# Performance work log

Hardware: AMD Instinct MI355X
Metric: run time of the kernel (lower is better)

## Reference

```python
"""One inference step of a hybrid diffusion / flow-matching backbone (2 layers), shared weights.

Layer pattern (DEPTH layers, single mixer sub-layer each, adaLN-modulated pre-RMSNorm, gated residual):
  even layers: [multi-scale pooling mixer A (4 channel groups, windows 2/4/8/16) || 2-D neighbourhood
               attention B (8 heads, 8x16 clamped grid window + learned 2-D relative bias, plus all
               context keys in one softmax)], one combined input projection, one output projection.
  odd layers:  [short gated conv mixer C (width-3 depthwise) || Conformer conv module D (GLU, width-31
               depthwise, LayerNorm, swish)], one combined input projection, one output projection.
  Every branch carries a SiLU gate path of its own width (Mamba-block widening) instead of an FFN.
  Context tokens are an un-noised prefix: same weights, modulated by c_ctx, read only context tokens.

Inputs:
  x_prompt (BATCH, SEQ, D_MODEL)            context tokens of new requests (group i)
  x_sample (DEC_BATCH, DEC_SEQ, D_MODEL)    noisy latent tokens on a (DEC_SEQ//GRID_W, GRID_W) grid (group ii)
  cache_k, cache_v (DEC_BATCH, N_EVEN, N_HEADS_B, PAST_LEN, HEAD_DIM_B)  cached context keys/values
  c (DEC_BATCH, D_MODEL) conditioning vectors; c_ctx (D_MODEL,) learned context modulation vector
  followed by the weights.
Outputs (tuple):
  y_prompt  (BATCH, SEQ, D_MODEL)
  y_sample  (DEC_BATCH, DEC_SEQ, D_MODEL)
  new_cache_k (BATCH, N_EVEN, N_HEADS_B, SEQ, HEAD_DIM_B)
  new_cache_v (BATCH, N_EVEN, N_HEADS_B, SEQ, HEAD_DIM_B)
"""
import jax, jax.numpy as jnp
from jax import lax

D_MODEL = 1024
BATCH = 16
SEQ = 256
DEPTH = 2
DEC_BATCH = 2
DEC_SEQ = 1024
PAST_LEN = 256

GRID_W = 64
W_A = D_MODEL // 2
N_POOL_GROUPS = 4
POOL_GROUP = W_A // N_POOL_GROUPS
POOL_HALF = (1, 2, 4, 8)
N_HEADS_B = 8
HEAD_DIM_B = (D_MODEL // 2) // N_HEADS_B
W_B = N_HEADS_B * HEAD_DIM_B
WIN_H = 8
WIN_W = 16
W_C = D_MODEL // 2
W_D = D_MODEL // 2
CONV_C = 3
CONV_D = 31
N_EVEN = (DEPTH + 1) // 2
N_ODD = DEPTH // 2
IN_EVEN = 2 * W_A + 4 * W_B
IN_ODD = 4 * W_C + 3 * W_D
EPS = 1e-6


def rmsnorm(x, g):
    xf = x.astype(jnp.float32)
    y = xf * lax.rsqrt(jnp.mean(xf * xf, axis=-1, keepdims=True) + EPS)
    return (y * g.astype(jnp.float32)).astype(x.dtype)


def layernorm(x, g, b):
    xf = x.astype(jnp.float32)
    mu = jnp.mean(xf, axis=-1, keepdims=True)
    var = jnp.mean(jnp.square(xf - mu), axis=-1, keepdims=True)
    y = (xf - mu) * lax.rsqrt(var + EPS)
    return (y * g.astype(jnp.float32) + b.astype(jnp.float32)).astype(x.dtype)


def modulated_norm(x, cond, norm_g, w_mod, b_mod):
    m = jax.nn.silu(cond) @ w_mod + b_mod
    shift, scale, gate = jnp.split(m, 3, axis=-1)
    return rmsnorm(x, norm_g) * (1 + scale) + shift, gate


def depthwise_conv(x, w, width):
    return lax.conv_general_dilated(x, w[:, None, :], window_strides=(1,),
                                    padding=[(width // 2, width // 2)],
                                    dimension_numbers=('NWC', 'WIO', 'NWC'),
                                    feature_group_count=x.shape[-1])


def pool_mixer(u, w_pool, pool_scale):
    bsz, t, _ = u.shape
    uf = u.astype(jnp.float32).reshape(bsz, t, N_POOL_GROUPS, POOL_GROUP)
    cs = jnp.concatenate([jnp.zeros((bsz, 1, N_POOL_GROUPS, POOL_GROUP), jnp.float32),
                          jnp.cumsum(uf, axis=1)], axis=1)
    pos = jnp.arange(t)[:, None]
    half = jnp.array(POOL_HALF, dtype=jnp.int32)[None, :]
    lo = jnp.clip(pos - half, 0, t)
    hi = jnp.clip(pos + half, 0, t)
    gidx = jnp.arange(N_POOL_GROUPS)[None, :]
    win_sum = cs[:, hi, gidx] - cs[:, lo, gidx]
    mean = win_sum / (hi - lo).astype(jnp.float32)[None, :, :, None]
    p = (mean - uf).astype(u.dtype)
    y = jnp.einsum('btgc,gcd->btgd', p, w_pool).reshape(bsz, t, W_A)
    return y * pool_scale


def context_attention(q, k, v):
    bsz, l = q.shape[:2]
    s = jnp.einsum('bqhd,bkhd->bhqk', q, k).astype(jnp.float32) * (HEAD_DIM_B ** -0.5)
    p = jax.nn.softmax(s, axis=-1).astype(v.dtype)
    return jnp.einsum('bhqk,bkhd->bqhd', p, v).reshape(bsz, l, W_B)


def neighbourhood_attention(q, k, v, kc, vc, rpb):
    bsz, t = q.shape[:2]
    rows = t // GRID_W
    kh = min(WIN_H, rows)
    kw = min(WIN_W, GRID_W)
    qg = q.reshape(bsz, rows, GRID_W, N_HEADS_B, HEAD_DIM_B)
    kg = k.reshape(bsz, rows, GRID_W, N_HEADS_B, HEAD_DIM_B)
    vg = v.reshape(bsz, rows, GRID_W, N_HEADS_B, HEAD_DIM_B)
    r = jnp.arange(rows)
    row_idx = jnp.clip(r - kh // 2, 0, rows - kh)[:, None] + jnp.arange(kh)[None, :]
    k_band = kg[:, row_idx]
    v_band = vg[:, row_idx]
    col = jnp.arange(GRID_W)
    col_start = jnp.clip(col - kw // 2, 0, GRID_W - kw)
    col_ok = (col[None, :] >= col_start[:, None]) & (col[None, :] < col_start[:, None] + kw)
    dr = row_idx - r[:, None] + (WIN_H - 1)
    dc = jnp.clip(col[None, :] - col[:, None], -(WIN_W - 1), WIN_W - 1) + (WIN_W - 1)
    bias = rpb[:, dr[:, None, :, None], dc[None, :, None, :]].astype(jnp.float32)
    scale = HEAD_DIM_B ** -0.5
    s_loc = jnp.einsum('brqhd,brkwhd->bhrqkw', qg, k_band).astype(jnp.float32) * scale + bias
    s_loc = jnp.where(col_ok[:, None, :], s_loc, -jnp.inf)
    s_ctx = jnp.einsum('brqhd,bhld->bhrql', qg, kc).astype(jnp.float32) * scale
    n_loc = kh * GRID_W
    s = jnp.concatenate([s_loc.reshape(bsz, N_HEADS_B, rows, GRID_W, n_loc), s_ctx], axis=-1)
    p = jax.nn.softmax(s, axis=-1).astype(v.dtype)
    p_loc = p[..., :n_loc].reshape(bsz, N_HEADS_B, rows, GRID_W, kh, GRID_W)
    p_ctx = p[..., n_loc:]
    o = (jnp.einsum('bhrqkw,brkwhd->brqhd', p_loc, v_band)
         + jnp.einsum('bhrql,bhld->brqhd', p_ctx, vc))
    return o.reshape(bsz, t, W_B)


def even_layer(x, cond, ctx_kv, norm_g, w_mod, b_mod, w_in, w_pool, pool_scale, rpb, w_out):
    bsz, t, _ = x.shape
    h, gate = modulated_norm(x, cond, norm_g, w_mod, b_mod)
    proj = h @ w_in
    u_a, g_a, q, k, v, g_b = jnp.split(
        proj, [W_A, 2 * W_A, 2 * W_A + W_B, 2 * W_A + 2 * W_B, 2 * W_A + 3 * W_B], axis=-1)
    q = q.reshape(bsz, t, N_HEADS_B, HEAD_DIM_B)
    k = k.reshape(bsz, t, N_HEADS_B, HEAD_DIM_B)
    v = v.reshape(bsz, t, N_HEADS_B, HEAD_DIM_B)
    a_out = pool_mixer(u_a, w_pool, pool_scale) * jax.nn.silu(g_a)
    if ctx_kv is None:
        att = context_attention(q, k, v)
        kv = (k.transpose(0, 2, 1, 3), v.transpose(0, 2, 1, 3))
    else:
        att = neighbourhood_attention(q, k, v, ctx_kv[0], ctx_kv[1], rpb)
        kv = None
    b_out = att * jax.nn.silu(g_b)
    y = jnp.concatenate([a_out, b_out], axis=-1) @ w_out
    return x + gate * y, kv


def odd_layer(x, cond, norm_g, w_mod, b_mod, w_in, conv_c, conv_d, conv_d_b, ln_g, ln_b, w_out):
    h, gate = modulated_norm(x, cond, norm_g, w_mod, b_mod)
    proj = h @ w_in
    b_c, c_c, x_c, g_c, a_d, b_d, g_d = jnp.split(
        proj, [W_C, 2 * W_C, 3 * W_C, 4 * W_C, 4 * W_C + W_D, 4 * W_C + 2 * W_D], axis=-1)
    c_out = b_c * depthwise_conv(c_c * x_c, conv_c, CONV_C) * jax.nn.silu(g_c)
    z = depthwise_conv(a_d * jax.nn.sigmoid(b_d), conv_d, CONV_D) + conv_d_b
    z = jax.nn.silu(layernorm(z, ln_g, ln_b))
    d_out = z * jax.nn.silu(g_d)
    y = jnp.concatenate([c_out, d_out], axis=-1) @ w_out
    return x + gate * y


def setup_inputs(seed: int = 0) -> dict:
    key = jax.random.key(seed)
    ks = jax.random.split(key, 24)
    nrm = lambda k, s: jax.random.normal(k, s, jnp.float32)
    D = D_MODEL
    return {
        "x_prompt": nrm(ks[0], (BATCH, SEQ, D)),
        "x_sample": nrm(ks[1], (DEC_BATCH, DEC_SEQ, D)),
        "cache_k": nrm(ks[2], (DEC_BATCH, N_EVEN, N_HEADS_B, PAST_LEN, HEAD_DIM_B)),
        "cache_v": nrm(ks[3], (DEC_BATCH, N_EVEN, N_HEADS_B, PAST_LEN, HEAD_DIM_B)),
        "c": nrm(ks[4], (DEC_BATCH, D)),
        "c_ctx": nrm(ks[5], (D,)),
        "norm_g": 1.0 + 0.02 * nrm(ks[6], (DEPTH, D)),
        "w_mod": 0.5 * D ** -0.5 * nrm(ks[7], (DEPTH, D, 3 * D)),
        "b_mod": 0.02 * nrm(ks[8], (DEPTH, 3 * D)),
        "w_in_even": D ** -0.5 * nrm(ks[9], (N_EVEN, D, IN_EVEN)),
        "w_pool": POOL_GROUP ** -0.5 * nrm(ks[10], (N_EVEN, N_POOL_GROUPS, POOL_GROUP, POOL_GROUP)),
        "pool_scale": 1.0 + 0.1 * nrm(ks[11], (N_EVEN, W_A)),
        "rpb": 0.1 * nrm(ks[12], (N_EVEN, N_HEADS_B, 2 * WIN_H - 1, 2 * WIN_W - 1)),
        "w_out_even": (W_A + W_B) ** -0.5 * nrm(ks[13], (N_EVEN, W_A + W_B, D)),
        "w_in_odd": D ** -0.5 * nrm(ks[14], (N_ODD, D, IN_ODD)),
        "conv_c": CONV_C ** -0.5 * nrm(ks[15], (N_ODD, CONV_C, W_C)),
        "conv_d": CONV_D ** -0.5 * nrm(ks[16], (N_ODD, CONV_D, W_D)),
        "conv_d_b": 0.02 * nrm(ks[17], (N_ODD, W_D)),
        "ln_g": 1.0 + 0.02 * nrm(ks[18], (N_ODD, W_D)),
        "ln_b": 0.02 * nrm(ks[19], (N_ODD, W_D)),
        "w_out_odd": (W_C + W_D) ** -0.5 * nrm(ks[20], (N_ODD, W_C + W_D, D)),
        "final_g": 1.0 + 0.02 * nrm(ks[21], (D,)),
    }


def reference(x_prompt, x_sample, cache_k, cache_v, c, c_ctx, norm_g, w_mod, b_mod,
              w_in_even, w_pool, pool_scale, rpb, w_out_even, w_in_odd, conv_c, conv_d,
              conv_d_b, ln_g, ln_b, w_out_odd, final_g):
    cond_ctx = c_ctx[None, None, :]
    cond_lat = c[:, None, :]
    xp, xs = x_prompt, x_sample
    new_k, new_v = [], []
    for layer in range(DEPTH):
        i = layer // 2
        common = (norm_g[layer], w_mod[layer], b_mod[layer])
        if layer % 2 == 0:
            ew = (w_in_even[i], w_pool[i], pool_scale[i], rpb[i], w_out_even[i])
            xp, kv = even_layer(xp, cond_ctx, None, *common, *ew)
            new_k.append(kv[0])
            new_v.append(kv[1])
            xs, _ = even_layer(xs, cond_lat, (cache_k[:, i], cache_v[:, i]), *common, *ew)
        else:
            ow = (w_in_odd[i], conv_c[i], conv_d[i], conv_d_b[i], ln_g[i], ln_b[i], w_out_odd[i])
            xp = odd_layer(xp, cond_ctx, *common, *ow)
            xs = odd_layer(xs, cond_lat, *common, *ow)
    y_prompt = rmsnorm(xp, final_g)
    y_sample = rmsnorm(xs, final_g)
    new_cache_k = jnp.stack(new_k, axis=1)
    new_cache_v = jnp.stack(new_v, axis=1)
    return (y_prompt, y_sample, new_cache_k, new_cache_v)
```

## Files before the change

### kernel.hip

```cpp
#include <hip/hip_runtime.h>
#include <hip/hip_cooperative_groups.h>
#include <cstdio>
namespace cg = cooperative_groups;

#define PROBE_REPEAT 0x00
#define PROBE_SYNC2 0
#ifndef MULTI_LAUNCH
#define MULTI_LAUNCH 0
#endif

typedef unsigned short u16;
using bf16x8 = __attribute__((ext_vector_type(8))) short;
using f32x4 = __attribute__((ext_vector_type(4))) float;
using u32x4 = __attribute__((ext_vector_type(4))) unsigned;
using u32x2 = __attribute__((ext_vector_type(2))) unsigned;

constexpr int D = 1024;
constexpr int NP = 4096;
constexpr int NS = 2048;
constexpr int NTOK = NP + NS;
constexpr int IN_E = 3072;
constexpr int IN_O = 3584;
constexpr int NTHR = 256;
constexpr int SMEM_BYTES = 64 * 1024;

struct P {
  const float *x_prompt, *x_sample, *cache_k, *cache_v, *c, *c_ctx, *norm_g, *w_mod, *b_mod, *w_in_even, *w_pool,
      *pool_scale, *rpb, *w_out_even, *w_in_odd, *conv_c, *conv_d, *conv_d_b, *ln_g, *ln_b, *w_out_odd, *final_g;
  float* out;
  float* mod;
  u16 *wt_in_even, *wt_out_even, *wt_in_odd, *wt_out_odd, *wpt;
  u16 *h, *proj, *cat;
  u16 *kcb, *vcb;
  float *rowss;
  float *bias1;
  float* x1;
  unsigned* bar;
  unsigned long long use_cg;
};

typedef __bf16 hbf2 __attribute__((ext_vector_type(2)));
typedef float hf2 __attribute__((ext_vector_type(2)));
__device__ __forceinline__ unsigned pack2(float a, float b) {
  const hf2 v = {a, b};
  return __builtin_bit_cast(unsigned, __builtin_convertvector(v, hbf2));
}
__device__ __forceinline__ u16 f2bf(float f) { return (u16)(pack2(f, 0.f) & 0xffffu); }
__device__ __forceinline__ float bf2f(u16 h) { return __uint_as_float(((unsigned)h) << 16); }
using nf4 = __attribute__((ext_vector_type(4))) float;
__device__ __forceinline__ float4 ld_nt(const float* p) {
  const nf4 v = __builtin_nontemporal_load(reinterpret_cast<const nf4*>(p));
  return make_float4(v.x, v.y, v.z, v.w);
}
__device__ __forceinline__ void st_nt(float* p, float4 v) {
  nf4 q; q.x = v.x; q.y = v.y; q.z = v.z; q.w = v.w;
  __builtin_nontemporal_store(q, reinterpret_cast<nf4*>(p));
}
__device__ __forceinline__ float bflo(unsigned u) { return __uint_as_float(u << 16); }
__device__ __forceinline__ float bfhi(unsigned u) { return __uint_as_float(u & 0xffff0000u); }
__device__ __forceinline__ float silu_f(float x) { return x * __builtin_amdgcn_rcpf(1.f + __expf(-x)); }
__device__ __forceinline__ float sigmoid_f(float x) { return __builtin_amdgcn_rcpf(1.f + __expf(-x)); }
__device__ __forceinline__ float wave_sum(float v) {
#pragma unroll
  for (int o = 32; o >= 1; o >>= 1) v += __shfl_xor(v, o);
  return v;
}
__device__ __forceinline__ int cond_of_token(int tok) { return tok < NP ? 0 : 1 + ((tok - NP) >> 10); }

__device__ void mod_unit(const P& p, int u, float* sm) {
  const int layer = u / 96, cg32 = u % 96;
  const int tid = threadIdx.x;
  float* sc = sm;
  float* red = sm + 3 * 1024;
  __syncthreads();
#pragma unroll
  for (int q = 0; q < 12; ++q) {
    const int i = tid + q * NTHR;
    const int cv = i >> 10, k = i & 1023;
    const float v = (cv == 0) ? p.c_ctx[k] : p.c[(cv - 1) * 1024 + k];
    sc[i] = silu_f(v);
  }
  __syncthreads();
  const int cq = tid & 7, ks = tid >> 3;
  const float* W = p.w_mod + (size_t)layer * 1024 * 3072 + cg32 * 32 + cq * 4;
  float a[3][4] = {};
#pragma unroll 8
  for (int i = 0; i < 32; ++i) {
    int k = ks * 32 + i;
    const nf4 wq = __builtin_nontemporal_load(reinterpret_cast<const nf4*>(W + (size_t)k * 3072));
    float4 w = make_float4(wq.x, wq.y, wq.z, wq.w);
#pragma unroll
    for (int cv = 0; cv < 3; ++cv) {
      float s = sc[cv * 1024 + k];
      a[cv][0] += s * w.x; a[cv][1] += s * w.y; a[cv][2] += s * w.z; a[cv][3] += s * w.w;
    }
  }
#pragma unroll
  for (int cv = 0; cv < 3; ++cv)
#pragma unroll
    for (int j = 0; j < 4; ++j) {
      float v = a[cv][j];
      v += __shfl_xor(v, 8); v += __shfl_xor(v, 16); v += __shfl_xor(v, 32);
      a[cv][j] = v;
    }
  const int lane = tid & 63, wid = tid >> 6;
  if (lane < 8) {
#pragma unroll
    for (int cv = 0; cv < 3; ++cv)
#pragma unroll
      for (int j = 0; j < 4; ++j) red[wid * 96 + cv * 32 + lane * 4 + j] = a[cv][j];
  }
  __syncthreads();
  if (tid < 96) {
    int cv = tid >> 5, col = tid & 31;
    float v = red[tid] + red[96 + tid] + red[192 + tid] + red[288 + tid];
    int n = cg32 * 32 + col;
    v += p.b_mod[layer * 3072 + n];
    p.mod[(layer * 3 + cv) * 3072 + n] = v;
  }
}

__device__ __forceinline__ int perm_row_general(int s) {
  const int tile = s >> 7, c = s & 127, wc = c >> 6, q = c & 63;
  const int n = ((q >> 5) << 1) | ((q >> 2) & 1), i = (((q >> 3) & 3) << 2) | (q & 3);
  return tile * 128 + wc * 64 + n * 16 + i;
}
__device__ __forceinline__ int perm_row_odd(int s) {
  if (s >= 3072) return perm_row_general(s);
  const int region = s >> 9, ch = s & 511;
  const int type = (region == 0 || region == 3) ? 0 : (region <= 2 ? 1 : 2);
  const int member = (region == 0 || region == 1 || region == 4) ? 0 : 1;
  const int chunk = ch >> 6, wc = (ch >> 5) & 1, cw = ch & 31;
  const int n = member * 2 + ((cw >> 2) & 1), i = ((cw >> 3) << 2) | (cw & 3);
  return (type * 8 + chunk) * 128 + wc * 64 + n * 16 + i;
}
template <int MODE>
__device__ void transpose_tile(const float* __restrict__ src, u16* __restrict__ dst, int K, int N, int t, float* sm) {
  const int tid = threadIdx.x;
  const int ntn = N >> 6;
  const int k0 = (t / ntn) * 64, n0 = (t % ntn) * 64;
  __syncthreads();
  {
    const int r = tid >> 4, c4 = tid & 15;
#pragma unroll
    for (int i = 0; i < 4; ++i) {
      int k = r + 16 * i;
      const nf4 vq = __builtin_nontemporal_load(reinterpret_cast<const nf4*>(src + (size_t)(k0 + k) * N + n0 + c4 * 4));
      float4 v = make_float4(vq.x, vq.y, vq.z, vq.w);
      float* d = sm + k * 65 + c4 * 4;
      d[0] = v.x; d[1] = v.y; d[2] = v.z; d[3] = v.w;
    }
  }
  __syncthreads();
  {
    const int kc = tid & 7, nl = tid >> 3;
#pragma unroll
    for (int i = 0; i < 2; ++i) {
      int n = nl + 32 * i;
      float v[8];
#pragma unroll
      for (int j = 0; j < 8; ++j) v[j] = sm[(kc * 8 + j) * 65 + n];
      u32x4 o;
      o.x = pack2(v[0], v[1]); o.y = pack2(v[2], v[3]); o.z = pack2(v[4], v[5]); o.w = pack2(v[6], v[7]);
      const int drow = MODE == 0 ? (n0 + n) : (MODE == 1 ? perm_row_general(n0 + n) : perm_row_odd(n0 + n));
      *reinterpret_cast<u32x4*>(dst + (size_t)drow * K + k0 + kc * 8) = o;
    }
  }
}

struct TpDesc { const float* src; u16* dst; int K, N, mode, k0, n0; };
__device__ __forceinline__ TpDesc tp_desc(const P& p, int t) {
  TpDesc d;
  int tt;
  if (t < 768) { d.src = p.w_in_even; d.dst = p.wt_in_even; d.K = 1024; d.N = 3072; d.mode = 1; tt = t; }
  else if (t < 1024) { d.src = p.w_out_even; d.dst = p.wt_out_even; d.K = 1024; d.N = 1024; d.mode = 1; tt = t - 768; }
  else if (t < 1920) { d.src = p.w_in_odd; d.dst = p.wt_in_odd; d.K = 1024; d.N = 3584; d.mode = 2; tt = t - 1024; }
  else if (t < 2176) { d.src = p.w_out_odd; d.dst = p.wt_out_odd; d.K = 1024; d.N = 1024; d.mode = 1; tt = t - 1920; }
  else { const int q = t - 2176, g = q >> 2; d.src = p.w_pool + g * 16384; d.dst = p.wpt + g * 16384; d.K = 128; d.N = 128; d.mode = 0; tt = q & 3; }
  const int ntn = d.N >> 6;
  d.k0 = (tt / ntn) * 64; d.n0 = (tt % ntn) * 64;
  return d;
}
__device__ void transpose_stream(const P& p, int tfirst, int tstep, int tend, float* sm) {
  const int tid = threadIdx.x;
  const int r = tid >> 4, c4 = tid & 15;
  const int kc = tid & 7, nl = tid >> 3;
  if (tfirst >= tend) return;
  TpDesc d = tp_desc(p, tfirst);
  float4 v[4];
#pragma unroll
  for (int i = 0; i < 4; ++i) v[i] = ld_nt(d.src + (size_t)(d.k0 + r + 16 * i) * d.N + d.n0 + c4 * 4);
  for (int t = tfirst; t < tend; t += tstep) {
    __syncthreads();
#pragma unroll
    for (int i = 0; i < 4; ++i) {
      float* q = sm + (r + 16 * i) * 65 + c4 * 4;
      q[0] = v[i].x; q[1] = v[i].y; q[2] = v[i].z; q[3] = v[i].w;
    }
    const TpDesc cur = d;
    if (t + tstep < tend) {
      d = tp_desc(p, t + tstep);
#pragma unroll
      for (int i = 0; i < 4; ++i) v[i] = ld_nt(d.src + (size_t)(d.k0 + r + 16 * i) * d.N + d.n0 + c4 * 4);
    }
    __syncthreads();
#pragma unroll
    for (int i = 0; i < 2; ++i) {
      const int n = nl + 32 * i;
      float w[8];
#pragma unroll
      for (int j = 0; j < 8; ++j) w[j] = sm[(kc * 8 + j) * 65 + n];
      u32x4 o;
      o.x = pack2(w[0], w[1]); o.y = pack2(w[2], w[3]); o.z = pack2(w[4], w[5]); o.w = pack2(w[6], w[7]);
      const int sc = cur.n0 + n;
      const int drow = cur.mode == 0 ? sc : (cur.mode == 1 ? perm_row_general(sc) : perm_row_odd(sc));
      *reinterpret_cast<u32x4*>(cur.dst + (size_t)drow * cur.K + cur.k0 + kc * 8) = o;
    }
  }
}

__device__ void phase0(const P& p, char* smem) {
  float* sm = reinterpret_cast<float*>(smem);
  constexpr int T0 = 192, T1 = T0 + 768, T2 = T1 + 256, T3 = T2 + 896, T4 = T3 + 256, T5 = T4 + 16;
  auto do_unit = [&](int u) {
    if (u < T0) mod_unit(p, u, sm);
    else if (u < T1) transpose_tile<1>(p.w_in_even, p.wt_in_even, 1024, 3072, u - T0, sm);
    else if (u < T2) transpose_tile<1>(p.w_out_even, p.wt_out_even, 1024, 1024, u - T1, sm);
    else if (u < T3) transpose_tile<2>(p.w_in_odd, p.wt_in_odd, 1024, 3584, u - T2, sm);
    else if (u < T4) transpose_tile<1>(p.w_out_odd, p.wt_out_odd, 1024, 1024, u - T3, sm);
    else { int t = u - T4; int g = t >> 2; transpose_tile<0>(p.w_pool + g * 16384, p.wpt + g * 16384, 128, 128, t & 3, sm); }
  };
  if (gridDim.x == 512) {
    const int b = blockIdx.x;
    if (b < 192) {
      do_unit(b);
      transpose_stream(p, b, 192, 576, sm);
    } else {
      transpose_stream(p, 576 + (b - 192), 320, T5 - T0, sm);
    }
    return;
  }
  for (int u = blockIdx.x; u < T5; u += gridDim.x) do_unit(u);
}

__device__ void phase_norm(const P& p, int layer, const float* xa, const float* xb) {
  const int lane = threadIdx.x & 63, wid = threadIdx.x >> 6;
  if (layer == 0) {
    for (int prow = blockIdx.x * 4 + wid; prow < IN_O; prow += gridDim.x * 4) {
      const u16* wrow = p.wt_in_odd + (size_t)prow * D + lane * 16;
      const u32x4 w0 = *reinterpret_cast<const u32x4*>(wrow), w1 = *reinterpret_cast<const u32x4*>(wrow + 8);
      const float wf[16] = {bflo(w0.x), bfhi(w0.x), bflo(w0.y), bfhi(w0.y), bflo(w0.z), bfhi(w0.z), bflo(w0.w), bfhi(w0.w),
                            bflo(w1.x), bfhi(w1.x), bflo(w1.y), bfhi(w1.y), bflo(w1.z), bfhi(w1.z), bflo(w1.w), bfhi(w1.w)};
#pragma unroll
      for (int cv = 0; cv < 3; ++cv) {
        const float* sh = p.mod + (size_t)(3 + cv) * 3072 + lane * 16;
        float a = 0.f;
#pragma unroll
        for (int q = 0; q < 4; ++q) {
          const float4 s4 = *reinterpret_cast<const float4*>(sh + q * 4);
          a += s4.x * wf[q * 4] + s4.y * wf[q * 4 + 1] + s4.z * wf[q * 4 + 2] + s4.w * wf[q * 4 + 3];
        }
        a = wave_sum(a);
        if (lane == 0) p.bias1[cv * IN_O + prow] = a;
      }
    }
    for (int i = blockIdx.x * NTHR + threadIdx.x; i < 2 * 32768; i += gridDim.x * NTHR) {
      const float* src = (i < 32768 ? p.cache_k : p.cache_v) + (size_t)(i & 32767) * 8;
      u16* dst = (i < 32768 ? p.kcb : p.vcb) + (size_t)(i & 32767) * 8;
      const float4 a = ld_nt(src), c = ld_nt(src + 4);
      u32x4 o; o.x = pack2(a.x, a.y); o.y = pack2(a.z, a.w); o.z = pack2(c.x, c.y); o.w = pack2(c.z, c.w);
      *reinterpret_cast<u32x4*>(dst) = o;
    }
  }
  const float* g = p.norm_g + layer * 1024;
  for (int tok = blockIdx.x * 4 + wid; tok < NTOK; tok += gridDim.x * 4) {
    const float* x = tok < NP ? xa + (size_t)tok * D : xb + (size_t)(tok - NP) * D;
    const float* m = p.mod + (size_t)(layer * 3 + cond_of_token(tok)) * 3072;
    float4 v[4], ggv[4], shv[4], scv[4];
    float ss = 0.f;
#pragma unroll
    for (int i = 0; i < 4; ++i) {
      const int k = i * 256 + lane * 4;
      v[i] = *reinterpret_cast<const float4*>(x + k);
      ggv[i] = *reinterpret_cast<const float4*>(g + k);
      shv[i] = *reinterpret_cast<const float4*>(m + k);
      scv[i] = *reinterpret_cast<const float4*>(m + 1024 + k);
    }
#pragma unroll
    for (int i = 0; i < 4; ++i) ss += v[i].x * v[i].x + v[i].y * v[i].y + v[i].z * v[i].z + v[i].w * v[i].w;
    ss = wave_sum(ss);
    const float rinv = rsqrtf(ss * (1.f / 1024.f) + 1e-6f);
#pragma unroll
    for (int i = 0; i < 4; ++i) {
      const int k = i * 256 + lane * 4;
      const float4 gg = ggv[i], sh = shv[i], sc = scv[i];
      float h0 = v[i].x * rinv * gg.x * (1.f + sc.x) + sh.x;
      float h1 = v[i].y * rinv * gg.y * (1.f + sc.y) + sh.y;
      float h2 = v[i].z * rinv * gg.z * (1.f + sc.z) + sh.z;
      float h3 = v[i].w * rinv * gg.w * (1.f + sc.w) + sh.w;
      u32x2 o; o.x = pack2(h0, h1); o.y = pack2(h2, h3);
      *reinterpret_cast<u32x2*>(p.h + (size_t)tok * D + k) = o;
    }
  }
}

template <int EPI, int BM>
__device__ void gemm_phase(const P& p, const u16* __restrict__ A, const u16* __restrict__ Bt, int N, char* smem) {
  constexpr int K = 1024, BK = 64;
  const int tid = threadIdx.x, wid = tid >> 6, lane = tid & 63, wr = wid >> 1, wc = wid & 1, fr = lane & 15, fq = lane >> 4;
  const int NT = N >> 7;
  constexpr int MI = BM / 32;
  constexpr int NAL = BM / 32;
  const int ntiles = (NTOK / BM) * NT;
  const int srow = tid >> 3;
  const int schunk = (tid & 7) ^ ((tid >> 4) & 7);
  const u16* ga = nullptr; const u16* gb = nullptr;
  if ((int)blockIdx.x < ntiles) {
    const int mt0 = blockIdx.x / NT, nt0 = blockIdx.x % NT;
    ga = A + (size_t)(mt0 * BM + srow) * K + schunk * 8;
    gb = Bt + (size_t)(nt0 * 128 + srow) * K + schunk * 8;
    __syncthreads();
#pragma unroll
    for (int i = 0; i < NAL; ++i)
      __builtin_amdgcn_global_load_lds((const unsigned*)(ga + (size_t)(32 * i) * K), (unsigned*)(smem + i * 4096 + tid * 16), 16, 0, 0);
#pragma unroll
    for (int i = 0; i < 4; ++i)
      __builtin_amdgcn_global_load_lds((const unsigned*)(gb + (size_t)(32 * i) * K), (unsigned*)(smem + 16384 + i * 4096 + tid * 16), 16, 0, 0);
  }
  for (int tile = blockIdx.x; tile < ntiles; tile += gridDim.x) {
    const int mt = tile / NT, nt = tile % NT;
    const int brow = mt * BM, bcol = nt * 128;
    f32x4 acc[MI][4] = {};
    for (int t = 0; t < K / BK; ++t) {
      char* SA = smem + (t & 1) * 32768;
      char* SB = SA + 16384;
      asm volatile("s_waitcnt vmcnt(0)" ::: "memory");
      __syncthreads();
      if (t + 1 < K / BK) {
        char* NA = smem + ((t + 1) & 1) * 32768;
#pragma unroll
        for (int i = 0; i < NAL; ++i)
          __builtin_amdgcn_global_load_lds((const unsigned*)(ga + (size_t)(32 * i) * K + (t + 1) * BK), (unsigned*)(NA + i * 4096 + tid * 16), 16, 0, 0);
#pragma unroll
        for (int i = 0; i < 4; ++i)
          __builtin_amdgcn_global_load_lds((const unsigned*)(gb + (size_t)(32 * i) * K + (t + 1) * BK), (unsigned*)(NA + 16384 + i * 4096 + tid * 16), 16, 0, 0);
      } else {
        const int tn = tile + gridDim.x;
        if (tn < ntiles) {
          const int mtn = tn / NT, ntn = tn % NT;
          ga = A + (size_t)(mtn * BM + srow) * K + schunk * 8;
          gb = Bt + (size_t)(ntn * 128 + srow) * K + schunk * 8;
#pragma unroll
          for (int i = 0; i < NAL; ++i)
            __builtin_amdgcn_global_load_lds((const unsigned*)(ga + (size_t)(32 * i) * K), (unsigned*)(smem + i * 4096 + tid * 16), 16, 0, 0);
#pragma unroll
          for (int i = 0; i < 4; ++i)
            __builtin_amdgcn_global_load_lds((const unsigned*)(gb + (size_t)(32 * i) * K), (unsigned*)(smem + 16384 + i * 4096 + tid * 16), 16, 0, 0);
        }
      }
#pragma unroll
      for (int kk = 0; kk < 2; ++kk) {
        bf16x8 af[MI], bfr[4];
#pragma unroll
        for (int m = 0; m < MI; ++m) {
          const int r = wr * (BM / 2) + m * 16 + fr;
          af[m] = *reinterpret_cast<const bf16x8*>(SA + r * 128 + (((kk * 4 + fq) ^ ((r >> 1) & 7)) << 4));
        }
#pragma unroll
        for (int n = 0; n < 4; ++n) {
          const int r = wc * 64 + n * 16 + fr;
          bfr[n] = *reinterpret_cast<const bf16x8*>(SB + r * 128 + (((kk * 4 + fq) ^ ((r >> 1) & 7)) << 4));
        }
#pragma unroll
        for (int m = 0; m < MI; ++m)
#pragma unroll
          for (int n = 0; n < 4; ++n) acc[m][n] = __builtin_amdgcn_mfma_f32_16x16x32_bf16(bfr[n], af[m], acc[m][n], 0, 0, 0);
      }
    }
    if (EPI == 0) {
      const bool gate_tile = (nt >= 4 && nt < 8) || nt >= 20;
#pragma unroll
      for (int m = 0; m < MI; ++m) {
        const int row = brow + wr * (BM / 2) + m * 16 + fr;
#pragma unroll
        for (int np = 0; np < 2; ++np) {
          const int col = bcol + wc * 64 + np * 32 + fq * 8;
          float v[8];
#pragma unroll
          for (int j = 0; j < 4; ++j) { v[j] = acc[m][np * 2][j]; v[4 + j] = acc[m][np * 2 + 1][j]; }
          if (gate_tile) {
#pragma unroll
            for (int j = 0; j < 8; ++j) v[j] = silu_f(v[j]);
          }
          u32x4 o; o.x = pack2(v[0], v[1]); o.y = pack2(v[2], v[3]); o.z = pack2(v[4], v[5]); o.w = pack2(v[6], v[7]);
          *reinterpret_cast<u32x4*>(p.proj + (size_t)row * IN_E + col) = o;
          if (brow < NP && nt >= 12 && nt < 20) {
            const bool isv = nt >= 16;
            float* dst = p.out + (size_t)NTOK * D + (isv ? (size_t)16 * 8 * 256 * 64 : 0);
            const int cc = col - (isv ? 2048 : 1536);
            const int b = row >> 8, tt = row & 255, hh = cc >> 6, dd = cc & 63;
            float* d2 = dst + (((size_t)b * 8 + hh) * 256 + tt) * 64 + dd;
            st_nt(d2, make_float4(v[0], v[1], v[2], v[3]));
            st_nt(d2 + 4, make_float4(v[4], v[5], v[6], v[7]));
          }
        }
      }
    } else if (EPI == 2) {
      {
        const int cv = cond_of_token(brow);
        float rinv[MI];
#pragma unroll
        for (int m = 0; m < MI; ++m) {
          const float* rs = p.rowss + (size_t)(brow + wr * (BM / 2) + m * 16 + fr) * 16;
          const float4 a = *reinterpret_cast<const float4*>(rs), b2 = *reinterpret_cast<const float4*>(rs + 4);
          const float4 c2 = *reinterpret_cast<const float4*>(rs + 8), d2 = *reinterpret_cast<const float4*>(rs + 12);
          const float tot = (a.x + a.y + a.z + a.w) + (b2.x + b2.y + b2.z + b2.w) + (c2.x + c2.y + c2.z + c2.w) + (d2.x + d2.y + d2.z + d2.w);
          rinv[m] = rsqrtf(tot * (1.f / 1024.f) + 1e-6f);
        }
#pragma unroll
        for (int n = 0; n < 4; ++n) {
          const float4 bz = *reinterpret_cast<const float4*>(p.bias1 + (size_t)cv * IN_O + bcol + wc * 64 + n * 16 + fq * 4);
#pragma unroll
          for (int m = 0; m < MI; ++m) {
            acc[m][n][0] = acc[m][n][0] * rinv[m] + bz.x; acc[m][n][1] = acc[m][n][1] * rinv[m] + bz.y;
            acc[m][n][2] = acc[m][n][2] * rinv[m] + bz.z; acc[m][n][3] = acc[m][n][3] * rinv[m] + bz.w;
          }
        }
      }
      if (nt < 24) {
        const int type = nt >> 3, chunk = nt & 7;
#pragma unroll
        for (int m = 0; m < MI; ++m) {
          const int row = brow + wr * (BM / 2) + m * 16 + fr;
          float v[8];
#pragma unroll
          for (int nl = 0; nl < 2; ++nl)
#pragma unroll
            for (int j = 0; j < 4; ++j) {
              const float a = acc[m][nl][j], b = acc[m][2 + nl][j];
              v[nl * 4 + j] = type == 0 ? a * silu_f(b) : (type == 1 ? a * b : a * sigmoid_f(b));
            }
          u32x4 o; o.x = pack2(v[0], v[1]); o.y = pack2(v[2], v[3]); o.z = pack2(v[4], v[5]); o.w = pack2(v[6], v[7]);
          *reinterpret_cast<u32x4*>(p.proj + (size_t)row * 2048 + type * 512 + chunk * 64 + wc * 32 + fq * 8) = o;
        }
      } else {
#pragma unroll
        for (int m = 0; m < MI; ++m) {
          const int row = brow + wr * (BM / 2) + m * 16 + fr;
#pragma unroll
          for (int np = 0; np < 2; ++np) {
            float v[8];
#pragma unroll
            for (int j = 0; j < 4; ++j) { v[j] = silu_f(acc[m][np * 2][j]); v[4 + j] = silu_f(acc[m][np * 2 + 1][j]); }
            u32x4 o; o.x = pack2(v[0], v[1]); o.y = pack2(v[2], v[3]); o.z = pack2(v[4], v[5]); o.w = pack2(v[6], v[7]);
            *reinterpret_cast<u32x4*>(p.proj + (size_t)row * 2048 + 1536 + (nt - 24) * 128 + wc * 64 + np * 32 + fq * 8) = o;
          }
        }
      }
    } else {
      const int layer = (EPI == 1) ? 0 : 1;
      float ssq[MI] = {};
#pragma unroll
      for (int np = 0; np < 2; ++np) {
        const int col = bcol + wc * 64 + np * 32 + fq * 8;
        float4 n0 = {}, n1 = {};
        if (EPI == 1) { n0 = *reinterpret_cast<const float4*>(p.norm_g + 1024 + col); n1 = *reinterpret_cast<const float4*>(p.norm_g + 1024 + col + 4); }
#pragma unroll
        for (int m = 0; m < MI; ++m) {
          const int row = brow + wr * (BM / 2) + m * 16 + fr;
          const int cv = cond_of_token(row);
          const float* gate = p.mod + (size_t)(layer * 3 + cv) * 3072 + 2048 + col;
          const float4 g0 = *reinterpret_cast<const float4*>(gate);
          const float4 g1 = *reinterpret_cast<const float4*>(gate + 4);
          const float* xin = (EPI == 1) ? (row < NP ? p.x_prompt + (size_t)row * D + col : p.x_sample + (size_t)(row - NP) * D + col)
                                        : p.x1 + (size_t)row * D + col;
          const float4 x0 = ld_nt(xin);
          const float4 x1v = ld_nt(xin + 4);
          float4 o0, o1;
          o0.x = x0.x + g0.x * acc[m][np * 2][0]; o0.y = x0.y + g0.y * acc[m][np * 2][1];
          o0.z = x0.z + g0.z * acc[m][np * 2][2]; o0.w = x0.w + g0.w * acc[m][np * 2][3];
          o1.x = x1v.x + g1.x * acc[m][np * 2 + 1][0]; o1.y = x1v.y + g1.y * acc[m][np * 2 + 1][1];
          o1.z = x1v.z + g1.z * acc[m][np * 2 + 1][2]; o1.w = x1v.w + g1.w * acc[m][np * 2 + 1][3];
          float* xo = p.x1 + (size_t)row * D + col;
          *reinterpret_cast<float4*>(xo) = o0;
          *reinterpret_cast<float4*>(xo + 4) = o1;
          if (EPI == 1) {
            const float* sc = p.mod + (size_t)(3 + cv) * 3072 + 1024 + col;
            const float4 s0 = *reinterpret_cast<const float4*>(sc), s1 = *reinterpret_cast<const float4*>(sc + 4);
            ssq[m] += o0.x * o0.x + o0.y * o0.y + o0.z * o0.z + o0.w * o0.w + o1.x * o1.x + o1.y * o1.y + o1.z * o1.z + o1.w * o1.w;
            u32x4 hv;
            hv.x = pack2(o0.x * n0.x * (1.f + s0.x), o0.y * n0.y * (1.f + s0.y)); hv.y = pack2(o0.z * n0.z * (1.f + s0.z), o0.w * n0.w * (1.f + s0.w));
            hv.z = pack2(o1.x * n1.x * (1.f + s1.x), o1.y * n1.y * (1.f + s1.y)); hv.w = pack2(o1.z * n1.z * (1.f + s1.z), o1.w * n1.w * (1.f + s1.w));
            *reinterpret_cast<u32x4*>(p.h + (size_t)row * D + col) = hv;
          }
        }
      }
      if (EPI == 1) {
#pragma unroll
        for (int m = 0; m < MI; ++m) {
          float v = ssq[m];
          v += __shfl_xor(v, 16); v += __shfl_xor(v, 32);
          if (fq == 0) p.rowss[(size_t)(brow + wr * (BM / 2) + m * 16 + fr) * 16 + nt * 2 + wc] = v;
        }
      }
    }
  }
}

template <int MODE>
__device__ void attn_unit(const P& p, int u, char* smem) {
  const int tid = threadIdx.x, wid = tid >> 6, lane = tid & 63, fr = lane & 15, fq = lane >> 4;
  char* Ks = smem;
  u16* Vt = reinterpret_cast<u16*>(smem + 16384);
  float* rpl = reinterpret_cast<float*>(smem + 16384 + 18432);
  int h, qtok0, b, r = 0;
  if (MODE == 0) { b = u >> 5; h = (u >> 2) & 7; qtok0 = b * 256 + (u & 3) * 64; }
  else { b = u >> 7; r = (u >> 3) & 15; h = u & 7; qtok0 = NP + b * 1024 + r * 64; }
  constexpr int NSS = MODE == 0 ? 2 : 6;
  const int c0 = wid * 16;
  int ksc = c0 - 8; ksc = ksc < 0 ? 0 : (ksc > 32 ? 32 : ksc);
  const int rs = (r - 4) < 0 ? 0 : ((r - 4) > 8 ? 8 : (r - 4));
  bf16x8 qf[2];
  {
    const u16* q = p.proj + (size_t)(qtok0 + wid * 16 + fr) * IN_E + 1024 + h * 64 + fq * 8;
    qf[0] = *reinterpret_cast<const bf16x8*>(q);
    qf[1] = *reinterpret_cast<const bf16x8*>(q + 32);
  }
  u32x2 gbv[4];
#pragma unroll
  for (int dt = 0; dt < 4; ++dt)
    gbv[dt] = *reinterpret_cast<const u32x2*>(p.proj + (size_t)(qtok0 + wid * 16 + fr) * IN_E + 2560 + h * 64 + dt * 16 + fq * 4);
  const int cq = c0 + fr;
  int cstart = cq - 8; cstart = cstart < 0 ? 0 : (cstart > 48 ? 48 : cstart);
  float mrun = -1e30f, lrun = 0.f;
  f32x4 o[4] = {};
  const float scale = 0.125f;
  const int krow = tid >> 3, kchunk = tid & 7;
  const int vkey = tid & 127, vdh = tid >> 7;
  u32x4 kr[4], vr[4];
  auto prefetch = [&](int ss) {
    const u16* kb; const u16* vb; int ld;
    if (MODE == 0) { kb = p.proj + (size_t)(b * 256 + ss * 128) * IN_E + 1536 + h * 64; vb = kb + 512; ld = IN_E; }
    else if (ss < 4) { kb = p.proj + (size_t)(NP + b * 1024 + (rs + ss * 2) * 64) * IN_E + 1536 + h * 64; vb = kb + 512; ld = IN_E; }
    else { kb = p.kcb + ((size_t)(b * 8 + h) * 256 + (ss - 4) * 128) * 64; vb = p.vcb + ((size_t)(b * 8 + h) * 256 + (ss - 4) * 128) * 64; ld = 64; }
#pragma unroll
    for (int i = 0; i < 4; ++i) kr[i] = *reinterpret_cast<const u32x4*>(kb + (size_t)(krow + 32 * i) * ld + kchunk * 8);
#pragma unroll
    for (int i = 0; i < 4; ++i) vr[i] = *reinterpret_cast<const u32x4*>(vb + (size_t)vkey * ld + vdh * 32 + i * 8);
  };
  prefetch(0);
  if (MODE == 1) {
    __syncthreads();
    for (int i = tid; i < 15 * 31; i += NTHR) rpl[i] = p.rpb[h * 465 + i];
  }
#pragma unroll 1
  for (int ss = 0; ss < NSS; ++ss) {
    const bool local = (MODE == 1 && ss < 4);
    __syncthreads();
#pragma unroll
    for (int i = 0; i < 4; ++i) {
      const int row = krow + 32 * i;
      *reinterpret_cast<u32x4*>(Ks + row * 128 + ((kchunk ^ ((row >> 1) & 7)) << 4)) = kr[i];
    }
    {
      u16* vt = Vt + (vkey >> 6) * 4608 + (vdh * 32) * 72 + (vkey & 63);
#pragma unroll
      for (int i = 0; i < 4; ++i) {
        const unsigned w[4] = {vr[i].x, vr[i].y, vr[i].z, vr[i].w};
#pragma unroll
        for (int j = 0; j < 4; ++j) {
          vt[(i * 8 + 2 * j) * 72] = (u16)(w[j] & 0xffff);
          vt[(i * 8 + 2 * j + 1) * 72] = (u16)(w[j] >> 16);
        }
      }
    }
    if (ss + 1 < NSS) prefetch(ss + 1);
    __syncthreads();
#pragma unroll
    for (int s2 = 0; s2 < 2; ++s2) {
      const u16* Vs = Vt + s2 * 4608;
      const int nchunk = local ? 1 : 2;
      const int kbase = local ? ksc : 0;
      const float* rp = rpl + (rs + ss * 2 + s2 - r + 7) * 31 + 15 - cq;
      for (int ch = 0; ch < nchunk; ++ch) {
        f32x4 sv[2];
#pragma unroll
        for (int t2 = 0; t2 < 2; ++t2) {
          const int koff = kbase + ch * 32 + t2 * 16;
          const int row = s2 * 64 + koff + fr;
          const int sw = (row >> 1) & 7;
          const bf16x8 kf0 = *reinterpret_cast<const bf16x8*>(Ks + row * 128 + ((fq ^ sw) << 4));
          const bf16x8 kf1 = *reinterpret_cast<const bf16x8*>(Ks + row * 128 + (((4 + fq) ^ sw) << 4));
          f32x4 z = {0.f, 0.f, 0.f, 0.f};
          z = __builtin_amdgcn_mfma_f32_16x16x32_bf16(kf0, qf[0], z, 0, 0, 0);
          z = __builtin_amdgcn_mfma_f32_16x16x32_bf16(kf1, qf[1], z, 0, 0, 0);
          if (local) {
#pragma unroll
            for (int j = 0; j < 4; ++j) {
              const int ck = koff + fq * 4 + j;
              int dcl = ck - cq; dcl = dcl < -15 ? -15 : (dcl > 15 ? 15 : dcl);
              const float bias = rp[dcl + cq];
              const bool ok = (ck >= cstart) && (ck < cstart + 16);
              z[j] = ok ? z[j] * scale + bias : -1e30f;
            }
          } else {
#pragma unroll
            for (int j = 0; j < 4; ++j) z[j] *= scale;
          }
          sv[t2] = z;
        }
        float mx = fmaxf(fmaxf(fmaxf(sv[0][0], sv[0][1]), fmaxf(sv[0][2], sv[0][3])), fmaxf(fmaxf(sv[1][0], sv[1][1]), fmaxf(sv[1][2], sv[1][3])));
        mx = fmaxf(mx, __shfl_xor(mx, 16));
        mx = fmaxf(mx, __shfl_xor(mx, 32));
        const float mnew = fmaxf(mrun, mx);
        const float corr = __expf(mrun - mnew);
        mrun = mnew;
        float pv[8];
        float psum = 0.f;
#pragma unroll
        for (int j = 0; j < 4; ++j) { pv[j] = __expf(sv[0][j] - mnew); pv[4 + j] = __expf(sv[1][j] - mnew); }
#pragma unroll
        for (int j = 0; j < 8; ++j) psum += pv[j];
        lrun = lrun * corr + psum;
        u32x4 pk;
        pk.x = pack2(pv[0], pv[1]); pk.y = pack2(pv[2], pv[3]); pk.z = pack2(pv[4], pv[5]); pk.w = pack2(pv[6], pv[7]);
        const bf16x8 pfrag = __builtin_bit_cast(bf16x8, pk);
        const int k0 = kbase + ch * 32;
#pragma unroll
        for (int dt = 0; dt < 4; ++dt) {
          const u16* vp = Vs + (dt * 16 + fr) * 72 + k0 + fq * 4;
          u32x2 v0 = *reinterpret_cast<const u32x2*>(vp);
          u32x2 v1 = *reinterpret_cast<const u32x2*>(vp + 16);
          u32x4 vv; vv.x = v0.x; vv.y = v0.y; vv.z = v1.x; vv.w = v1.y;
          f32x4 oo = o[dt];
          oo[0] *= corr; oo[1] *= corr; oo[2] *= corr; oo[3] *= corr;
          o[dt] = __builtin_amdgcn_mfma_f32_16x16x32_bf16(__builtin_bit_cast(bf16x8, vv), pfrag, oo, 0, 0, 0);
        }
      }
    }
  }
  lrun += __shfl_xor(lrun, 16);
  lrun += __shfl_xor(lrun, 32);
  const float linv = 1.f / lrun;
  const int tok = qtok0 + wid * 16 + fr;
#pragma unroll
  for (int dt = 0; dt < 4; ++dt) {
    const int dd = h * 64 + dt * 16 + fq * 4;
    const u32x2 gb = gbv[dt];
    float r0 = o[dt][0] * linv * bflo(gb.x);
    float r1 = o[dt][1] * linv * bfhi(gb.x);
    float r2 = o[dt][2] * linv * bflo(gb.y);
    float r3 = o[dt][3] * linv * bfhi(gb.y);
    u32x2 ov; ov.x = pack2(r0, r1); ov.y = pack2(r2, r3);
    *reinterpret_cast<u32x2*>(p.cat + (size_t)tok * D + 512 + dd) = ov;
  }
}

template <int G>
__device__ void pool_unit(const P& p, int tile, char* smem) {
  constexpr int HALF = 1 << G;
  constexpr int NR = 64 + 2 * HALF;
  int tid = threadIdx.x;
  asm volatile("" : "+v"(tid));
  const int wid = tid >> 6, lane = tid & 63, fr = lane & 15, fq = lane >> 4;
  char* U = smem;
  char* W = smem + 80 * 272;
  const int T0 = tile * 64;
  int sb, se;
  if (T0 < NP) { sb = T0 & ~255; se = sb + 256; } else { sb = NP + ((T0 - NP) & ~1023); se = sb + 1024; }
  __syncthreads();
  {
    constexpr int NIT = (NR * 16 + NTHR - 1) / NTHR;
    u32x4 sv[NIT];
#pragma unroll
    for (int i = 0; i < NIT; ++i) {
      const int c = tid + i * NTHR, rr = c >> 4, c16 = c & 15;
      int tt = T0 - HALF + rr; tt = tt < sb ? sb : (tt >= se ? se - 1 : tt);
      sv[i] = *reinterpret_cast<const u32x4*>(p.proj + (size_t)tt * IN_E + G * 128 + c16 * 8);
    }
#pragma unroll
    for (int i = 0; i < NIT; ++i) {
      const int c = tid + i * NTHR, rr = c >> 4, c16 = c & 15;
      if (c < NR * 16) *reinterpret_cast<u32x4*>(U + rr * 272 + c16 * 16) = sv[i];
    }
  }
#pragma unroll
  for (int i = 0; i < 8; ++i) {
    const int c = tid + i * NTHR, rr = c >> 4, c16 = c & 15;
    *reinterpret_cast<u32x4*>(W + rr * 272 + c16 * 16) = *reinterpret_cast<const u32x4*>(p.wpt + (size_t)G * 16384 + rr * 128 + c16 * 8);
  }
  __syncthreads();
  const int t = T0 + wid * 16 + fr;
  int lo = t - HALF; lo = lo < sb ? sb : lo;
  int hi = t + HALF; hi = hi > se ? se : hi;
  const float inv = 1.f / (float)(hi - lo);
  f32x4 acc[8] = {};
#pragma unroll 1
  for (int ks = 0; ks < 4; ++ks) {
    const char* ub = U + (wid * 16 + fr) * 272 + (ks * 4 + fq) * 16;
    float sum[8] = {};
#pragma unroll
    for (int i = 0; i < 2 * HALF; ++i) {
      const int tt = t - HALF + i;
      const float m = (tt >= lo && tt < hi) ? 1.f : 0.f;
      const u32x4 w2 = *reinterpret_cast<const u32x4*>(ub + i * 272);
      sum[0] += m * bflo(w2.x); sum[1] += m * bfhi(w2.x); sum[2] += m * bflo(w2.y); sum[3] += m * bfhi(w2.y);
      sum[4] += m * bflo(w2.z); sum[5] += m * bfhi(w2.z); sum[6] += m * bflo(w2.w); sum[7] += m * bfhi(w2.w);
    }
    const u32x4 w = *reinterpret_cast<const u32x4*>(ub + HALF * 272);
    const float uu[8] = {bflo(w.x), bfhi(w.x), bflo(w.y), bfhi(w.y), bflo(w.z), bfhi(w.z), bflo(w.w), bfhi(w.w)};
    u32x4 pk;
    pk.x = pack2(sum[0] * inv - uu[0], sum[1] * inv - uu[1]);
    pk.y = pack2(sum[2] * inv - uu[2], sum[3] * inv - uu[3]);
    pk.z = pack2(sum[4] * inv - uu[4], sum[5] * inv - uu[5]);
    pk.w = pack2(sum[6] * inv - uu[6], sum[7] * inv - uu[7]);
    const bf16x8 af = __builtin_bit_cast(bf16x8, pk);
#pragma unroll
    for (int n = 0; n < 8; ++n) {
      const bf16x8 bfr = *reinterpret_cast<const bf16x8*>(W + (n * 16 + fr) * 272 + (ks * 4 + fq) * 16);
      acc[n] = __builtin_amdgcn_mfma_f32_16x16x32_bf16(bfr, af, acc[n], 0, 0, 0);
    }
  }
#pragma unroll
  for (int n = 0; n < 8; ++n) {
    const int dd = G * 128 + n * 16 + fq * 4;
    const float4 ps = *reinterpret_cast<const float4*>(p.pool_scale + dd);
    const u32x2 ga = *reinterpret_cast<const u32x2*>(p.proj + (size_t)t * IN_E + 512 + dd);
    u32x2 ov;
    ov.x = pack2(acc[n][0] * ps.x * bflo(ga.x), acc[n][1] * ps.y * bfhi(ga.x));
    ov.y = pack2(acc[n][2] * ps.z * bflo(ga.y), acc[n][3] * ps.w * bfhi(ga.y));
    *reinterpret_cast<u32x2*>(p.cat + (size_t)t * D + dd) = ov;
  }
}

__device__ void phase_even_mix(const P& p, char* smem) {
  if (gridDim.x == 512) {
    const int bx = blockIdx.x;
    if (bx < 256) {
      attn_unit<1>(p, bx, smem);
      const int q = bx, g = q & 3, tile = q >> 2;
      if (g == 0) pool_unit<0>(p, tile, smem); else if (g == 1) pool_unit<1>(p, tile, smem); else if (g == 2) pool_unit<2>(p, tile, smem); else pool_unit<3>(p, tile, smem);
    } else {
      attn_unit<0>(p, (bx - 256) * 2, smem);
      attn_unit<0>(p, (bx - 256) * 2 + 1, smem);
      if (bx < 384) {
        const int q = bx, g = q & 3, tile = q >> 2;
        if (g == 0) pool_unit<0>(p, tile, smem); else if (g == 1) pool_unit<1>(p, tile, smem); else if (g == 2) pool_unit<2>(p, tile, smem); else pool_unit<3>(p, tile, smem);
      }
    }
    return;
  }
  constexpr int U_N = 256, U_C = 512, U_P = 384;
  for (int u = blockIdx.x; u < U_N + U_C + U_P; u += gridDim.x) {
    if (u < U_N) attn_unit<1>(p, u, smem);
    else if (u < U_N + U_C) attn_unit<0>(p, u - U_N, smem);
    else {
      const int q = u - U_N - U_C, g = q & 3, tile = q >> 2;
      if (g == 0) pool_unit<0>(p, tile, smem); else if (g == 1) pool_unit<1>(p, tile, smem); else if (g == 2) pool_unit<2>(p, tile, smem); else pool_unit<3>(p, tile, smem);
    }
  }
}

__device__ void odd_unit(const P& p, int u, char* smem) {
  int tid = threadIdx.x;
  asm volatile("" : "+v"(tid));
  const int lane = tid & 63, wid = tid >> 6;
  u16* G = reinterpret_cast<u16*>(smem);
  float* red = reinterpret_cast<float*>(smem + 46 * 1024);
  const int t0 = u * 16;
  int sb, se;
  if (t0 < NP) { sb = t0 & ~255; se = sb + 256; } else { sb = NP + ((t0 - NP) & ~1023); se = sb + 1024; }
  const int ch = tid * 2;
  u32x4 sv[12];
#pragma unroll
  for (int i = 0; i < 12; ++i) {
    const int c = tid + i * NTHR, rr = c >> 6, c16 = c & 63;
    const int tt = t0 - 15 + rr;
    sv[i] = u32x4{0u, 0u, 0u, 0u};
    if (c < 46 * 64 && tt >= sb && tt < se) sv[i] = *reinterpret_cast<const u32x4*>(p.proj + (size_t)tt * 2048 + 1024 + c16 * 8);
  }
  unsigned cxw[18], bww[16], gdw[16];
#pragma unroll
  for (int q = 0; q < 18; ++q) {
    const int tt = t0 + q - 1;
    cxw[q] = 0u;
// ... 266 lines not shown
```

Baseline: 329.9 us.

## Store V row-major in LDS and read it with ds_read_tr16 transpose loads

In the attention unit, V tiles are now written to shared memory row-major with 16-byte vector stores, replacing the scalar 16-bit scattered transpose writes. The PV MFMA operand is then built with the gfx950 ds_read_tr16_b64 transpose-read instruction. This removes many narrow LDS stores and their bank conflicts, but changes the LDS layout and padding, and the rpb table moves to a new offset. Separately, the streamed, prefetching weight-transpose path in phase0 for the 512-block grid is removed in favour of the simple strided loop over units.

```diff
diff --git a/kernel.hip b/kernel.hip
--- a/kernel.hip
+++ b/kernel.hip
@@ -168,79 +168,17 @@
   }
 }
 
-struct TpDesc { const float* src; u16* dst; int K, N, mode, k0, n0; };
-__device__ __forceinline__ TpDesc tp_desc(const P& p, int t) {
-  TpDesc d;
-  int tt;
-  if (t < 768) { d.src = p.w_in_even; d.dst = p.wt_in_even; d.K = 1024; d.N = 3072; d.mode = 1; tt = t; }
-  else if (t < 1024) { d.src = p.w_out_even; d.dst = p.wt_out_even; d.K = 1024; d.N = 1024; d.mode = 1; tt = t - 768; }
-  else if (t < 1920) { d.src = p.w_in_odd; d.dst = p.wt_in_odd; d.K = 1024; d.N = 3584; d.mode = 2; tt = t - 1024; }
-  else if (t < 2176) { d.src = p.w_out_odd; d.dst = p.wt_out_odd; d.K = 1024; d.N = 1024; d.mode = 1; tt = t - 1920; }
-  else { const int q = t - 2176, g = q >> 2; d.src = p.w_pool + g * 16384; d.dst = p.wpt + g * 16384; d.K = 128; d.N = 128; d.mode = 0; tt = q & 3; }
-  const int ntn = d.N >> 6;
-  d.k0 = (tt / ntn) * 64; d.n0 = (tt % ntn) * 64;
-  return d;
-}
-__device__ void transpose_stream(const P& p, int tfirst, int tstep, int tend, float* sm) {
-  const int tid = threadIdx.x;
-  const int r = tid >> 4, c4 = tid & 15;
-  const int kc = tid & 7, nl = tid >> 3;
-  if (tfirst >= tend) return;
-  TpDesc d = tp_desc(p, tfirst);
-  float4 v[4];
-#pragma unroll
-  for (int i = 0; i < 4; ++i) v[i] = ld_nt(d.src + (size_t)(d.k0 + r + 16 * i) * d.N + d.n0 + c4 * 4);
-  for (int t = tfirst; t < tend; t += tstep) {
-    __syncthreads();
-#pragma unroll
-    for (int i = 0; i < 4; ++i) {
-      float* q = sm + (r + 16 * i) * 65 + c4 * 4;
-      q[0] = v[i].x; q[1] = v[i].y; q[2] = v[i].z; q[3] = v[i].w;
-    }
-    const TpDesc cur = d;
-    if (t + tstep < tend) {
-      d = tp_desc(p, t + tstep);
-#pragma unroll
-      for (int i = 0; i < 4; ++i) v[i] = ld_nt(d.src + (size_t)(d.k0 + r + 16 * i) * d.N + d.n0 + c4 * 4);
-    }
-    __syncthreads();
-#pragma unroll
-    for (int i = 0; i < 2; ++i) {
-      const int n = nl + 32 * i;
-      float w[8];
-#pragma unroll
-      for (int j = 0; j < 8; ++j) w[j] = sm[(kc * 8 + j) * 65 + n];
-      u32x4 o;
-      o.x = pack2(w[0], w[1]); o.y = pack2(w[2], w[3]); o.z = pack2(w[4], w[5]); o.w = pack2(w[6], w[7]);
-      const int sc = cur.n0 + n;
-      const int drow = cur.mode == 0 ? sc : (cur.mode == 1 ? perm_row_general(sc) : perm_row_odd(sc));
-      *reinterpret_cast<u32x4*>(cur.dst + (size_t)drow * cur.K + cur.k0 + kc * 8) = o;
-    }
-  }
-}
-
 __device__ void phase0(const P& p, char* smem) {
   float* sm = reinterpret_cast<float*>(smem);
   constexpr int T0 = 192, T1 = T0 + 768, T2 = T1 + 256, T3 = T2 + 896, T4 = T3 + 256, T5 = T4 + 16;
-  auto do_unit = [&](int u) {
+  for (int u = blockIdx.x; u < T5; u += gridDim.x) {
     if (u < T0) mod_unit(p, u, sm);
     else if (u < T1) transpose_tile<1>(p.w_in_even, p.wt_in_even, 1024, 3072, u - T0, sm);
     else if (u < T2) transpose_tile<1>(p.w_out_even, p.wt_out_even, 1024, 1024, u - T1, sm);
     else if (u < T3) transpose_tile<2>(p.w_in_odd, p.wt_in_odd, 1024, 3584, u - T2, sm);
     else if (u < T4) transpose_tile<1>(p.w_out_odd, p.wt_out_odd, 1024, 1024, u - T3, sm);
     else { int t = u - T4; int g = t >> 2; transpose_tile<0>(p.w_pool + g * 16384, p.wpt + g * 16384, 128, 128, t & 3, sm); }
-  };
-  if (gridDim.x == 512) {
-    const int b = blockIdx.x;
-    if (b < 192) {
-      do_unit(b);
-      transpose_stream(p, b, 192, 576, sm);
-    } else {
-      transpose_stream(p, 576 + (b - 192), 320, T5 - T0, sm);
-    }
-    return;
-  }
-  for (int u = blockIdx.x; u < T5; u += gridDim.x) do_unit(u);
+  }
 }
 
 __device__ void phase_norm(const P& p, int layer, const float* xa, const float* xb) {
@@ -511,8 +449,8 @@
 __device__ void attn_unit(const P& p, int u, char* smem) {
   const int tid = threadIdx.x, wid = tid >> 6, lane = tid & 63, fr = lane & 15, fq = lane >> 4;
   char* Ks = smem;
-  u16* Vt = reinterpret_cast<u16*>(smem + 16384);
-  float* rpl = reinterpret_cast<float*>(smem + 16384 + 18432);
+  char* Vr = smem + 16384;
+  float* rpl = reinterpret_cast<float*>(smem + 16384 + 20480);
   int h, qtok0, b, r = 0;
   if (MODE == 0) { b = u >> 5; h = (u >> 2) & 7; qtok0 = b * 256 + (u & 3) * 64; }
   else { b = u >> 7; r = (u >> 3) & 15; h = u & 7; qtok0 = NP + b * 1024 + r * 64; }
@@ -563,22 +501,14 @@
       *reinterpret_cast<u32x4*>(Ks + row * 128 + ((kchunk ^ ((row >> 1) & 7)) << 4)) = kr[i];
     }
     {
-      u16* vt = Vt + (vkey >> 6) * 4608 + (vdh * 32) * 72 + (vkey & 63);
-#pragma unroll
-      for (int i = 0; i < 4; ++i) {
-        const unsigned w[4] = {vr[i].x, vr[i].y, vr[i].z, vr[i].w};
-#pragma unroll
-        for (int j = 0; j < 4; ++j) {
-          vt[(i * 8 + 2 * j) * 72] = (u16)(w[j] & 0xffff);
-          vt[(i * 8 + 2 * j + 1) * 72] = (u16)(w[j] >> 16);
-        }
-      }
+      char* vrow = Vr + vkey * 160 + vdh * 64;
+#pragma unroll
+      for (int i = 0; i < 4; ++i) *reinterpret_cast<u32x4*>(vrow + i * 16) = vr[i];
     }
     if (ss + 1 < NSS) prefetch(ss + 1);
     __syncthreads();
 #pragma unroll
     for (int s2 = 0; s2 < 2; ++s2) {
-      const u16* Vs = Vt + s2 * 4608;
       const int nchunk = local ? 1 : 2;
       const int kbase = local ? ksc : 0;
       const float* rp = rpl + (rs + ss * 2 + s2 - r + 7) * 31 + 15 - cq;
@@ -628,9 +558,11 @@
         const int k0 = kbase + ch * 32;
 #pragma unroll
         for (int dt = 0; dt < 4; ++dt) {
-          const u16* vp = Vs + (dt * 16 + fr) * 72 + k0 + fq * 4;
-          u32x2 v0 = *reinterpret_cast<const u32x2*>(vp);
-          u32x2 v1 = *reinterpret_cast<const u32x2*>(vp + 16);
+          const char* vp = Vr + (s2 * 64 + k0 + fq * 4 + (fr >> 2)) * 160 + (dt * 16 + (fr & 3) * 4) * 2;
+          typedef short v4i16_t __attribute__((ext_vector_type(4)));
+          const v4i16_t t0 = __builtin_amdgcn_ds_read_tr16_b64_v4i16((__attribute__((address_space(3))) v4i16_t*)vp);
+          const v4i16_t t1 = __builtin_amdgcn_ds_read_tr16_b64_v4i16((__attribute__((address_space(3))) v4i16_t*)(vp + 16 * 160));
+          const u32x2 v0 = __builtin_bit_cast(u32x2, t0), v1 = __builtin_bit_cast(u32x2, t1);
           u32x4 vv; vv.x = v0.x; vv.y = v0.y; vv.z = v1.x; vv.w = v1.y;
           f32x4 oo = o[dt];
           oo[0] *= corr; oo[1] *= corr; oo[2] *= corr; oo[3] *= corr;
```

Result: no change. 329.4 us (-0.2%).
